# Kernel tuning notes

Hardware: AMD Instinct MI355X
Metric: run time of the kernel (lower is better)

## Reference

```python
import math
import jax
import jax.numpy as jnp
from jax import lax

D_MODEL = 2048
BATCH = 1
SEQ = 8192
DEPTH = 4
DEC_BATCH = 1
DEC_SEQ = 16384

N_EVEN = (DEPTH + 1) // 2
N_ODD = DEPTH // 2
EPS = 1e-6
Q_BLOCK = 128
GRID_W = 64
N_MEM = 256
D_FF = 5632

S5_WIDTH = D_MODEL // 2
S5_GROUP = 16
S5_GROUPS = S5_WIDTH // S5_GROUP
S5_STATE = 64
S5_DT_MIN = 1e-3
S5_DT_MAX = 1e-1
S5_LAMBDA_RE_MAX = -1e-4

DIFF_WIDTH = D_MODEL - S5_WIDTH
DIFF_HEAD = 64
DIFF_HEADS = DIFF_WIDTH // (2 * DIFF_HEAD)
DIFF_VHEAD = 2 * DIFF_HEAD
DIFF_SUBLN_EPS = 1e-5
EVEN_IN = S5_WIDTH + 3 * DIFF_WIDTH

GQA_HEAD = 128
GQA_HEADS = D_MODEL // GQA_HEAD
GQA_KV_HEADS = 4
GQA_GROUP = GQA_HEADS // GQA_KV_HEADS
ODD_IN = (GQA_HEADS + 2 * GQA_KV_HEADS) * GQA_HEAD
ROPE_AXIS = GQA_HEAD // 2
ROPE_THETA = 10000.0

X_HEADS = 4
X_HEAD = D_MODEL // X_HEADS


def rmsnorm(x, g, eps=EPS):
    xf = x.astype(jnp.float32)
    y = xf * lax.rsqrt(jnp.mean(xf * xf, axis=-1, keepdims=True) + eps)
    return (y * g.astype(jnp.float32)).astype(x.dtype)


def swiglu(h, w_gu, w_down):
    g, u = jnp.split(h @ w_gu, 2, axis=-1)
    return (jax.nn.silu(g) * u) @ w_down


def alibi_slopes(n):
    return jnp.asarray([2.0 ** (-8.0 * (i + 1) / n) for i in range(n)], dtype=jnp.float32)


def s5_combine(e1, e2):
    a1r, a1i, b1r, b1i = e1
    a2r, a2i, b2r, b2i = e2
    ar = a2r * a1r - a2i * a1i
    ai = a2r * a1i + a2i * a1r
    br = a2r * b1r - a2i * b1i + b2r
    bi = a2r * b1i + a2i * b1r + b2i
    return (ar, ai, br, bi)


def s5_mixer(u, lam_re, lam_im, log_dt, b_re, b_im, c_re, c_im, d_skip, glu_w, glu_b):
    bsz, L, _ = u.shape
    uf = u.astype(jnp.float32).reshape(bsz, L, S5_GROUPS, S5_GROUP)
    y = d_skip.astype(jnp.float32).reshape(S5_GROUPS, S5_GROUP) * uf
    for direction in range(2):
        lr = jnp.minimum(lam_re[direction].astype(jnp.float32), S5_LAMBDA_RE_MAX)
        li = lam_im[direction].astype(jnp.float32)
        dt = jnp.exp(log_dt[direction].astype(jnp.float32))[:, None]
        mag = jnp.exp(lr * dt)
        ab_re = mag * jnp.cos(li * dt)
        ab_im = mag * jnp.sin(li * dt)
        nr = ab_re - 1.0
        den = lr * lr + li * li
        f_re = ((nr * lr + ab_im * li) / den)[..., None]
        f_im = ((ab_im * lr - nr * li) / den)[..., None]
        br = b_re[direction].astype(jnp.float32)
        bi = b_im[direction].astype(jnp.float32)
        bb_re = f_re * br - f_im * bi
        bb_im = f_re * bi + f_im * br
        bu_re = jnp.einsum('blgh,gph->blgp', uf, bb_re)
        bu_im = jnp.einsum('blgh,gph->blgp', uf, bb_im)
        a_re = jnp.broadcast_to(ab_re, bu_re.shape)
        a_im = jnp.broadcast_to(ab_im, bu_im.shape)
        _, _, x_re, x_im = lax.associative_scan(
            s5_combine, (a_re, a_im, bu_re, bu_im), reverse=(direction == 1), axis=1)
        cr = c_re[direction].astype(jnp.float32)
        ci = c_im[direction].astype(jnp.float32)
        y = y + jnp.einsum('blgp,ghp->blgh', x_re, cr) - jnp.einsum('blgp,ghp->blgh', x_im, ci)
    y = y.reshape(bsz, L, S5_WIDTH).astype(u.dtype)
    g = jax.nn.gelu(y)
    return g * jax.nn.sigmoid(g @ glu_w + glu_b)


def diff_attention(q, k, v, lam, lambda_init, subln_g):
    bsz, H, _, L, d = q.shape
    nb = L // Q_BLOCK
    slopes = alibi_slopes(H)
    kpos = jnp.arange(L, dtype=jnp.int32)
    scale = d ** -0.5
    qb = q.reshape(bsz, H, 2, nb, Q_BLOCK, d).transpose(3, 0, 1, 2, 4, 5)
    starts = jnp.arange(nb, dtype=jnp.int32) * Q_BLOCK

    def block(args):
        qi, s0 = args
        qpos = s0 + jnp.arange(Q_BLOCK, dtype=jnp.int32)
        dist = jnp.abs(qpos[:, None] - kpos[None, :]).astype(jnp.float32)
        bias = -slopes[:, None, None] * dist
        s = jnp.einsum('bhmqd,bhmkd->bhmqk', qi, k,
                       preferred_element_type=jnp.float32) * scale + bias[None, :, None]
        p = jax.nn.softmax(s, axis=-1)
        a = p[:, :, 0] - lam * p[:, :, 1]
        return jnp.einsum('bhqk,bhke->bhqe', a.astype(v.dtype), v)

    o = lax.map(block, (qb, starts))
    o = o.transpose(1, 2, 0, 3, 4).reshape(bsz, H, L, 2 * d)
    return rmsnorm(o, subln_g, eps=DIFF_SUBLN_EPS) * (1.0 - lambda_init)


def even_mixer(h, w_in, w_out, lam_re, lam_im, log_dt, b_re, b_im, c_re, c_im, d_skip,
               glu_w, glu_b, lq1, lk1, lq2, lk2, subln_g, layer_idx):
    bsz, L, _ = h.shape
    z = h @ w_in
    u, q, k, v = jnp.split(z, [S5_WIDTH, S5_WIDTH + DIFF_WIDTH, S5_WIDTH + 2 * DIFF_WIDTH], axis=-1)
    ya = s5_mixer(u, lam_re, lam_im, log_dt, b_re, b_im, c_re, c_im, d_skip, glu_w, glu_b)
    q = q.reshape(bsz, L, DIFF_HEADS, 2, DIFF_HEAD).transpose(0, 2, 3, 1, 4)
    k = k.reshape(bsz, L, DIFF_HEADS, 2, DIFF_HEAD).transpose(0, 2, 3, 1, 4)
    v = v.reshape(bsz, L, DIFF_HEADS, DIFF_VHEAD).transpose(0, 2, 1, 3)
    lambda_init = 0.8 - 0.6 * math.exp(-0.3 * layer_idx)
    lam = (jnp.exp(jnp.sum(lq1.astype(jnp.float32) * lk1.astype(jnp.float32)))
           - jnp.exp(jnp.sum(lq2.astype(jnp.float32) * lk2.astype(jnp.float32))) + lambda_init)
    yb = diff_attention(q, k, v, lam, lambda_init, subln_g)
    yb = yb.transpose(0, 2, 1, 3).reshape(bsz, L, DIFF_WIDTH)
    return jnp.concatenate([ya, yb.astype(ya.dtype)], axis=-1) @ w_out


def axial_rope_tables(L):
    rows = L // GRID_W
    r = jnp.repeat(jnp.arange(rows, dtype=jnp.float32), GRID_W)
    c = jnp.tile(jnp.arange(GRID_W, dtype=jnp.float32), rows)
    inv = ROPE_THETA ** (-jnp.arange(0, ROPE_AXIS, 2, dtype=jnp.float32) / ROPE_AXIS)
    ang = jnp.stack([r[:, None] * inv, c[:, None] * inv], axis=1)
    return jnp.cos(ang), jnp.sin(ang)


def apply_axial_rope(x, cos, sin):
    xs = x.astype(jnp.float32).reshape(x.shape[:-1] + (2, 2, ROPE_AXIS // 2))
    x1 = xs[..., 0, :]
    x2 = xs[..., 1, :]
    o1 = x1 * cos - x2 * sin
    o2 = x2 * cos + x1 * sin
    return jnp.stack([o1, o2], axis=-2).reshape(x.shape).astype(x.dtype)


def gqa_attention(q, k, v):
    bsz, hk, g, L, d = q.shape
    nb = L // Q_BLOCK
    scale = d ** -0.5
    qb = q.reshape(bsz, hk, g, nb, Q_BLOCK, d).transpose(3, 0, 1, 2, 4, 5)

    def block(qi):
        s = jnp.einsum('bhgqd,bhkd->bhgqk', qi, k, preferred_element_type=jnp.float32) * scale
        p = jax.nn.softmax(s, axis=-1)
        return jnp.einsum('bhgqk,bhkd->bhgqd', p.astype(v.dtype), v)

    o = lax.map(block, qb)
    return o.transpose(1, 2, 3, 0, 4, 5).reshape(bsz, hk, g, L, d)


def odd_mixer(h, w_in, w_out, q_g, k_g, cos, sin):
    bsz, L, _ = h.shape
    z = h @ w_in
    q, k, v = jnp.split(z, [GQA_HEADS * GQA_HEAD, (GQA_HEADS + GQA_KV_HEADS) * GQA_HEAD], axis=-1)
    q = rmsnorm(q.reshape(bsz, L, GQA_HEADS, GQA_HEAD), q_g).transpose(0, 2, 1, 3)
    k = rmsnorm(k.reshape(bsz, L, GQA_KV_HEADS, GQA_HEAD), k_g).transpose(0, 2, 1, 3)
    v = v.reshape(bsz, L, GQA_KV_HEADS, GQA_HEAD).transpose(0, 2, 1, 3)
    q = apply_axial_rope(q, cos, sin).reshape(bsz, GQA_KV_HEADS, GQA_GROUP, L, GQA_HEAD)
    k = apply_axial_rope(k, cos, sin)
    o = gqa_attention(q, k, v)
    o = o.transpose(0, 3, 1, 2, 4).reshape(bsz, L, D_MODEL)
    return o @ w_out


def cross_attention(h, m, w_q, w_kv, w_o):
    bsz, L, _ = h.shape
    n = m.shape[1]
    q = (h @ w_q).reshape(bsz, L, X_HEADS, X_HEAD)
    k, v = jnp.split(m @ w_kv, 2, axis=-1)
    k = k.reshape(bsz, n, X_HEADS, X_HEAD)
    v = v.reshape(bsz, n, X_HEADS, X_HEAD)
    s = jnp.einsum('blhd,bnhd->bhln', q, k, preferred_element_type=jnp.float32) * (X_HEAD ** -0.5)
    p = jax.nn.softmax(s, axis=-1)
    o = jnp.einsum('bhln,bnhd->blhd', p.astype(v.dtype), v).reshape(bsz, L, D_MODEL)
    return o @ w_o


def encoder(x, mem, p):
    L = x.shape[1]
    cos, sin = axial_rope_tables(L)
    for l in range(DEPTH):
        x = x + 0.5 * swiglu(rmsnorm(x, p['ffn1_norm'][l]), p['ffn1_w_gu'][l], p['ffn1_w_down'][l])
        h = rmsnorm(x, p['mix_norm'][l])
        if l % 2 == 0:
            e = l // 2
            x = x + even_mixer(h, p['even_w_in'][e], p['even_w_out'][e],
                               p['s5_lambda_re'][e], p['s5_lambda_im'][e], p['s5_log_dt'][e],
                               p['s5_b_re'][e], p['s5_b_im'][e], p['s5_c_re'][e], p['s5_c_im'][e],
                               p['s5_d'][e], p['s5_glu_w'][e], p['s5_glu_b'][e],
                               p['diff_lambda_q1'][e], p['diff_lambda_k1'][e],
                               p['diff_lambda_q2'][e], p['diff_lambda_k2'][e],
                               p['diff_subln'][e], l)
        else:
            o = l // 2
            x = x + odd_mixer(h, p['odd_w_in'][o], p['odd_w_out'][o],
                              p['gqa_q_norm'][o], p['gqa_k_norm'][o], cos, sin)
        x = x + cross_attention(rmsnorm(x, p['cross_norm'][l]), rmsnorm(mem, p['mem_norm'][l]),
                                p['cross_w_q'][l], p['cross_w_kv'][l], p['cross_w_o'][l])
        x = x + 0.5 * swiglu(rmsnorm(x, p['ffn2_norm'][l]), p['ffn2_w_gu'][l], p['ffn2_w_down'][l])
    return rmsnorm(x, p['final_norm'])


def _dense(k, shape, fan_in):
    return jax.random.normal(k, shape, jnp.float32) * (fan_in ** -0.5)


# ... rest of the reference not shown
```

## Files before the change

### kernel.hip

```cpp
#include <hip/hip_runtime.h>
#include <cstdio>
#include <cstdint>

#define GAS __attribute__((address_space(1)))
#define LAS __attribute__((address_space(3)))
typedef unsigned short bf16_t;
typedef short bf16x8 __attribute__((ext_vector_type(8)));
typedef short s16x4 __attribute__((ext_vector_type(4)));
typedef float f32x2 __attribute__((ext_vector_type(2)));
typedef float f32x4 __attribute__((ext_vector_type(4)));
typedef float f32x8 __attribute__((ext_vector_type(8)));
typedef float f32x16 __attribute__((ext_vector_type(16)));
typedef unsigned u32x2 __attribute__((ext_vector_type(2)));
typedef unsigned u32x4 __attribute__((ext_vector_type(4)));
typedef GAS unsigned gu32;
#define RLX_AGENT __ATOMIC_RELAXED, __HIP_MEMORY_SCOPE_AGENT
#define LDS_WAIT() asm volatile("s_waitcnt lgkmcnt(0)" ::: "memory")
#define VM_WAIT() asm volatile("s_waitcnt vmcnt(0)" ::: "memory")
#define SBAR() __builtin_amdgcn_sched_barrier(0)

__device__ __forceinline__ unsigned cvt_pk_bf16(float lo, float hi) { unsigned r; asm volatile("v_cvt_pk_bf16_f32 %0, %1, %2" : "=v"(r) : "v"(lo), "v"(hi)); return r; }
__device__ __forceinline__ float bf2f(unsigned short b) { return __uint_as_float(((unsigned)b) << 16); }
__device__ __forceinline__ float bflo(unsigned w) { return __uint_as_float(w << 16); }
__device__ __forceinline__ float bfhi(unsigned w) { return __uint_as_float(w & 0xffff0000u); }
// ... 700 lines not shown
    { float* rope = (float*)(WSP(WS_MISC) + MISC_ROPE); const int gt = F.bid * NTHREADS + F.tid;
      if (gt < 256 * 32) { const int pos = gt >> 5, i = gt & 31; const float inv = powf(10000.0f, -(float)(2 * i) / 64.0f); float sn, cs; sincosf((float)pos * inv, &sn, &cs); rope[gt * 2] = cs; rope[gt * 2 + 1] = sn; }
      if (gt < 2) { float s1 = 0.f, s2 = 0.f; for (int q = 0; q < 64; ++q) { s1 += F.in[I_LQ1][gt * 64 + q] * F.in[I_LK1][gt * 64 + q]; s2 += F.in[I_LQ2][gt * 64 + q] * F.in[I_LK2][gt * 64 + q]; }
          const float linit = 0.8f - 0.6f * expf(-0.3f * (float)(2 * gt)); ((float*)(WSP(WS_MISC) + MISC_LAM))[gt * 2] = expf(s1) - expf(s2) + linit; ((float*)(WSP(WS_MISC) + MISC_LAM))[gt * 2 + 1] = linit; } }
}
__device__ __forceinline__ void s5_precompute_phase(const Frame& F) {
    for (int w = F.G - 1 - F.bid; w < 2 * S5G; w += F.G) s5_precompute_group(F, w / S5G, w % S5G);
}

#ifndef GQA_SDEPTH
#define GQA_SDEPTH 1
#endif
#ifndef DIFF_SDEPTH
#define DIFF_SDEPTH 1
#endif
#ifndef ATT_SETPRIO
#define ATT_SETPRIO 0
#endif
#if ATT_SETPRIO
#define ATT_PRIO(x) __builtin_amdgcn_s_setprio(x)
#else
#define ATT_PRIO(x) do {} while (0)
#endif
namespace att {
constexpr int NW = 8, QBLK = 32, KVBLK = 64, DV = 128;
constexpr float THR = 8.f;
__device__ __forceinline__ int crow(int r, int hi) { return (r & 3) + 8 * (r >> 2) + 4 * hi; }
template <int DQK> __device__ __forceinline__ int kswz(int row, int colB) { if (DQK == 128) return row * 256 + (colB ^ ((row & 7) << 4)); else return row * 128 + (colB ^ (((row >> 1) & 7) << 4)); }
__device__ __forceinline__ int v_st(int k, int c) { const int kk = (k & ~0xC) | ((k & 4) << 1) | ((k & 8) >> 1); return ((kk >> 3) * 4 + (c >> 5)) * 512 + ((kk & 7) * 32 + (c & 31)) * 2; }
__device__ __forceinline__ int v_rd_base(int lane) { return ((lane & 3) << 3) | (((lane >> 2) & 3) << 6) | (((lane >> 4) & 1) << 5) | (((lane >> 5) & 1) << 8); }
constexpr int v_rd_off(int d0, int ks, int half) { return d0 * 512 + ks * 4096 + half * 2048; }
template <int OFF> __device__ __forceinline__ s16x4 tr_read(int vb) { s16x4 r; asm volatile("ds_read_b64_tr_b16 %0, %1 offset:%2" : "=&v"(r) : "v"(vb), "i"(OFF) : "memory"); return r; }
template <int D0> __device__ __forceinline__ void pv_one(f32x16& od, int vb, bf16x8 pa0, bf16x8 pa1, bf16x8 pa2, bf16x8 pa3) {
  const s16x4 l0 = tr_read<v_rd_off(D0, 0, 0)>(vb), h0 = tr_read<v_rd_off(D0, 0, 1)>(vb), l1 = tr_read<v_rd_off(D0, 1, 0)>(vb), h1 = tr_read<v_rd_off(D0, 1, 1)>(vb);
  const s16x4 l2 = tr_read<v_rd_off(D0, 2, 0)>(vb), h2 = tr_read<v_rd_off(D0, 2, 1)>(vb), l3 = tr_read<v_rd_off(D0, 3, 0)>(vb), h3 = tr_read<v_rd_off(D0, 3, 1)>(vb);
  asm volatile("s_waitcnt lgkmcnt(0)" ::: "memory"); SBAR();
#define PK(L, H) (bf16x8){L[0], L[1], L[2], L[3], H[0], H[1], H[2], H[3]}
  ATT_PRIO(1);
  od = __builtin_amdgcn_mfma_f32_32x32x16_bf16(pa0, PK(l0, h0), od, 0, 0, 0);
  od = __builtin_amdgcn_mfma_f32_32x32x16_bf16(pa1, PK(l1, h1), od, 0, 0, 0);
  od = __builtin_amdgcn_mfma_f32_32x32x16_bf16(pa2, PK(l2, h2), od, 0, 0, 0);
  od = __builtin_amdgcn_mfma_f32_32x32x16_bf16(pa3, PK(l3, h3), od, 0, 0, 0);
  ATT_PRIO(0);
#undef PK
}
__device__ __forceinline__ void pv_d0(f32x16* o, int vb, bf16x8 pa0, bf16x8 pa1, bf16x8 pa2, bf16x8 pa3) {
  pv_one<0>(o[0], vb, pa0, pa1, pa2, pa3); pv_one<1>(o[1], vb, pa0, pa1, pa2, pa3); pv_one<2>(o[2], vb, pa0, pa1, pa2, pa3); pv_one<3>(o[3], vb, pa0, pa1, pa2, pa3);
}
template <int DQK> struct Cst { static constexpr float SCALE = DQK == 128 ? 0.088388347648318440f : 0.125f; static constexpr float C = SCALE * 1.4426950408889634f; };

template <int DQK>
__device__ __forceinline__ void partialSM(f32x16& p0, f32x16& p1, float& m_reg, float& mn, float& alpha) {
  constexpr float C = Cst<DQK>::C, SCALE = Cst<DQK>::SCALE;
  float pmax = p0[0];
#pragma unroll
  for (int r = 1; r < 16; ++r) pmax = fmaxf(pmax, p0[r]);
#pragma unroll
  for (int r = 0; r < 16; ++r) pmax = fmaxf(pmax, p1[r]);
  { auto rr = __builtin_amdgcn_permlane32_swap(__float_as_uint(pmax), __float_as_uint(pmax), false, false);
    pmax = fmaxf(__uint_as_float(rr[0]), __uint_as_float(rr[1])); }
  if (__builtin_expect(__all(pmax - m_reg <= THR / SCALE), 1)) { mn = m_reg; alpha = 1.f; }
  else { mn = fmaxf(m_reg, pmax); alpha = __builtin_amdgcn_exp2f((m_reg - mn) * C); m_reg = mn; }
  const float mnC = -mn * C;
#pragma unroll
  for (int r = 0; r < 16; ++r) p0[r] = fmaf(p0[r], C, mnC);
#pragma unroll
  for (int r = 0; r < 16; ++r) p1[r] = fmaf(p1[r], C, mnC);
#pragma unroll
  for (int r = 0; r < 16; ++r) p0[r] = __builtin_amdgcn_exp2f(p0[r]);
}
__device__ __forceinline__ void finishSM(f32x16& p0, f32x16& p1, float alpha, float& l_reg, bf16x8& pa0, bf16x8& pa1, bf16x8& pa2, bf16x8& pa3) {
#pragma unroll
  for (int r = 0; r < 16; ++r) p1[r] = __builtin_amdgcn_exp2f(p1[r]);
  float ps = 0;
#pragma unroll
  for (int r = 0; r < 16; ++r) ps += p0[r];
// ... 6 lines not shown
    unsigned b0 = cvt_pk_bf16(P[BASE + 4], P[BASE + 5]), b1 = cvt_pk_bf16(P[BASE + 6], P[BASE + 7]);                              \
    auto r0 = __builtin_amdgcn_permlane32_swap(a0, b0, false, false); auto r1 = __builtin_amdgcn_permlane32_swap(a1, b1, false, false); \
    u32x4 w = {r0[0], r1[0], r0[1], r1[1]}; OUT = *reinterpret_cast<bf16x8*>(&w); } while (0)
  PK4(p0, 0, pa0); PK4(p0, 8, pa1); PK4(p1, 0, pa2); PK4(p1, 8, pa3);
#undef PK4
}
template <int DQK, bool ALIBI>
__device__ __forceinline__ void qkt(f32x16& p0, f32x16& p1, const char* Ks, const bf16x8* qr, int r32, int hi, float dq, float sl) {
  if (ALIBI) {
    float dh = dq - (float)(4 * hi); asm volatile("" : "+v"(dh));
#pragma unroll
    for (int r = 0; r < 16; ++r) { const float c = (float)((r & 3) + 8 * (r >> 2)); p0[r] = -sl * fabsf(dh - c); p1[r] = -sl * fabsf(dh - (c + 32.f)); }
  } else { p0 = f32x16{}; p1 = f32x16{}; }
  ATT_PRIO(1);
#pragma unroll
  for (int d0 = 0; d0 < DQK / 16; ++d0) { const int cb = (d0 * 16 + hi * 8) * 2;
    const bf16x8 b0 = *reinterpret_cast<const bf16x8*>(Ks + kswz<DQK>(r32, cb));
    const bf16x8 b1 = *reinterpret_cast<const bf16x8*>(Ks + kswz<DQK>(32 + r32, cb));
    p0 = __builtin_amdgcn_mfma_f32_32x32x16_bf16(b0, qr[d0], p0, 0, 0, 0);
    p1 = __builtin_amdgcn_mfma_f32_32x32x16_bf16(b1, qr[d0], p1, 0, 0, 0); }
  ATT_PRIO(0);
}

template <int DQK, bool ALIBI, int SDEPTH, int LDKV>
__device__ __forceinline__ void attn_pass(const bf16_t* __restrict__ Qw, const bf16_t* __restrict__ Kh, const bf16_t* __restrict__ Vh, int seq, char* lds, f32x16 (&o)[4], float qpos, float sl, int tid) {
  constexpr int SHM_V = KVBLK * DV * 2, SHM_K = KVBLK * DQK * 2;
  const int wid = tid >> 6, lane = tid & 63, r32 = lane & 31, hi = lane >> 5;
  char* V_lds = lds; char* K_lds = lds + 2 * SHM_V;
  float* ws = (float*)(lds + 2 * SHM_V + 2 * SHM_K) + wid * 64; float* li_l = ws; float* al_l = ws + 32;
  float m_reg = -1e30f, l_reg = 0; bf16x8 qr[DQK / 16];
#pragma unroll
  for (int d0 = 0; d0 < 4; ++d0) o[d0] = f32x16{};
#pragma unroll
  for (int d0 = 0; d0 < DQK / 16; ++d0) qr[d0] = *reinterpret_cast<const bf16x8*>(Qw + d0 * 16);
  const int sr = tid >> 4, sc = (tid & 15) * 8, vst0 = v_st(sr, sc), vst1 = v_st(32 + sr, sc);
  const int kr = DQK == 128 ? sr : (tid >> 3), kc = DQK == 128 ? sc : (tid & 7) * 8;
  const int vb0 = (int)(uintptr_t)V_lds + v_rd_base(lane);
  struct { bf16x8 vs0, vs1, ks0, ks1; } sr_[SDEPTH];
#define SLOAD(i, k0) do { sr_[i].vs0 = *(const bf16x8*)(Vh + (size_t)((k0) + sr) * LDKV + sc); sr_[i].vs1 = *(const bf16x8*)(Vh + (size_t)((k0) + 32 + sr) * LDKV + sc); \
    sr_[i].ks0 = *(const bf16x8*)(Kh + (size_t)((k0) + kr) * LDKV + kc); if (DQK == 128) sr_[i].ks1 = *(const bf16x8*)(Kh + (size_t)((k0) + 32 + kr) * LDKV + kc); } while (0)
#define SWRITE(b, i) do { *(bf16x8*)(V_lds + (b) * SHM_V + vst0) = sr_[i].vs0; *(bf16x8*)(V_lds + (b) * SHM_V + vst1) = sr_[i].vs1; \
    *(bf16x8*)(K_lds + (b) * SHM_K + kswz<DQK>(kr, kc * 2)) = sr_[i].ks0; if (DQK == 128) *(bf16x8*)(K_lds + (b) * SHM_K + kswz<DQK>(32 + kr, kc * 2)) = sr_[i].ks1; } while (0)
#define SWAIT() do { if (SDEPTH == 1) asm volatile("s_waitcnt vmcnt(0)" ::: "memory"); else if (DQK == 128) asm volatile("s_waitcnt vmcnt(4)" ::: "memory"); else asm volatile("s_waitcnt vmcnt(3)" ::: "memory"); } while (0)
#define RESC(a) do { if (__any((a) < 1.f)) { if (hi == 0) al_l[r32] = (a); asm volatile("s_waitcnt lgkmcnt(0)" ::: "memory"); \
    _Pragma("unroll") for (int d = 0; d < 4; ++d) _Pragma("unroll") for (int r = 0; r < 16; ++r) o[d][r] *= al_l[crow(r, hi)]; } } while (0)
  f32x16 pA0, pA1, pB0, pB1; float mnA, mnB, alA, alB; bf16x8 pa0, pa1, pa2, pa3; const int NT = seq / KVBLK;
  constexpr int SE = 0, SO = SDEPTH - 1;
  SLOAD(SE, 0); asm volatile("s_waitcnt vmcnt(0)" ::: "memory"); SWRITE(0, SE); __syncthreads();
  qkt<DQK, ALIBI>(pA0, pA1, K_lds, qr, r32, hi, qpos, sl); partialSM<DQK>(pA0, pA1, m_reg, mnA, alA);
  SLOAD(SO, KVBLK); if (SDEPTH == 2) { if (2 < NT) SLOAD(SE, 2 * KVBLK); }
  SWAIT(); SWRITE(1, SO); __syncthreads();
  _Pragma("unroll 1") for (int j = 1; j + 1 < NT; j += 2) {
    SBAR(); qkt<DQK, ALIBI>(pB0, pB1, K_lds + SHM_K, qr, r32, hi, qpos - (float)(j * KVBLK), sl);
    finishSM(pA0, pA1, alA, l_reg, pa0, pa1, pa2, pa3); SBAR();
    SLOAD(SO, (j + SDEPTH) * KVBLK); SBAR();
    pv_d0(o, vb0, pa0, pa1, pa2, pa3); partialSM<DQK>(pB0, pB1, m_reg, mnB, alB);
    __syncthreads(); SWAIT(); SWRITE(0, SE);
    RESC(alB); __syncthreads();
    SBAR(); qkt<DQK, ALIBI>(pA0, pA1, K_lds, qr, r32, hi, qpos - (float)((j + 1) * KVBLK), sl);
    finishSM(pB0, pB1, alB, l_reg, pa0, pa1, pa2, pa3); SBAR();
    if (SDEPTH == 1 || j + 3 < NT) SLOAD(SE, (j + 1 + SDEPTH) * KVBLK); SBAR();
    pv_d0(o, vb0 + SHM_V, pa0, pa1, pa2, pa3); partialSM<DQK>(pA0, pA1, m_reg, mnA, alA);
    __syncthreads(); SWAIT(); SWRITE(1, SO);
    RESC(alA); __syncthreads();
  }
  SBAR(); qkt<DQK, ALIBI>(pB0, pB1, K_lds + SHM_K, qr, r32, hi, qpos - (float)((NT - 1) * KVBLK), sl);
  finishSM(pA0, pA1, alA, l_reg, pa0, pa1, pa2, pa3); SBAR();
  pv_d0(o, vb0, pa0, pa1, pa2, pa3); partialSM<DQK>(pB0, pB1, m_reg, mnB, alB);
  __syncthreads(); RESC(alB);
  finishSM(pB0, pB1, alB, l_reg, pa0, pa1, pa2, pa3); SBAR();
  pv_d0(o, vb0 + SHM_V, pa0, pa1, pa2, pa3);
  if (hi == 0) li_l[r32] = l_reg; asm volatile("s_waitcnt lgkmcnt(0)" ::: "memory");
#pragma unroll
  for (int r = 0; r < 16; ++r) { const float rl = __builtin_amdgcn_rcpf(li_l[crow(r, hi)]);
#pragma unroll
    for (int d0 = 0; d0 < 4; ++d0) o[d0][r] *= rl; }
#undef SLOAD
#undef SWRITE
#undef SWAIT
#undef RESC
}
template <int DQK, bool ALIBI, int LDKV>
__device__ __forceinline__ void attn_pass3(const bf16_t* __restrict__ Qw, const bf16_t* __restrict__ Kh, const bf16_t* __restrict__ Vh, int seq, char* lds, f32x16 (&o)[4], float qpos, float sl, int tid) {
  constexpr int SHM_V = KVBLK * DV * 2, SHM_K = KVBLK * DQK * 2;
  const int wid = tid >> 6, lane = tid & 63, r32 = lane & 31, hi = lane >> 5;
  char* V_lds = lds; char* K_lds = lds + 3 * SHM_V;
  float* ws = (float*)(lds + 3 * SHM_V + 3 * SHM_K) + wid * 64; float* li_l = ws; float* al_l = ws + 32;
  float m_reg = -1e30f, l_reg = 0; bf16x8 qr[DQK / 16];
#pragma unroll
  for (int d0 = 0; d0 < 4; ++d0) o[d0] = f32x16{};
#pragma unroll
  for (int d0 = 0; d0 < DQK / 16; ++d0) qr[d0] = *reinterpret_cast<const bf16x8*>(Qw + d0 * 16);
  const int sr = tid >> 4, sc = (tid & 15) * 8, vst0 = v_st(sr, sc), vst1 = v_st(32 + sr, sc);
  const int kr = DQK == 128 ? sr : (tid >> 3), kc = DQK == 128 ? sc : (tid & 7) * 8;
  const int vb0 = (int)(uintptr_t)V_lds + v_rd_base(lane);
  bf16x8 vs0, vs1, ks0, ks1;
#define SLOAD(k0) do { vs0 = *(const bf16x8*)(Vh + (size_t)((k0) + sr) * LDKV + sc); vs1 = *(const bf16x8*)(Vh + (size_t)((k0) + 32 + sr) * LDKV + sc); \
    ks0 = *(const bf16x8*)(Kh + (size_t)((k0) + kr) * LDKV + kc); if (DQK == 128) ks1 = *(const bf16x8*)(Kh + (size_t)((k0) + 32 + kr) * LDKV + kc); } while (0)
#define SWRITE(b) do { *(bf16x8*)(V_lds + (b) * SHM_V + vst0) = vs0; *(bf16x8*)(V_lds + (b) * SHM_V + vst1) = vs1; \
    *(bf16x8*)(K_lds + (b) * SHM_K + kswz<DQK>(kr, kc * 2)) = ks0; if (DQK == 128) *(bf16x8*)(K_lds + (b) * SHM_K + kswz<DQK>(32 + kr, kc * 2)) = ks1; } while (0)
#define RESC(a) do { if (__any((a) < 1.f)) { if (hi == 0) al_l[r32] = (a); asm volatile("s_waitcnt lgkmcnt(0)" ::: "memory"); \
    _Pragma("unroll") for (int d = 0; d < 4; ++d) _Pragma("unroll") for (int r = 0; r < 16; ++r) o[d][r] *= al_l[crow(r, hi)]; } } while (0)
  f32x16 pA0, pA1, pB0, pB1; float mnA, mnB, alA, alB; bf16x8 pa0, pa1, pa2, pa3; const int NT = seq / KVBLK;
  __syncthreads();
  SLOAD(0); asm volatile("s_waitcnt vmcnt(0)" ::: "memory"); SWRITE(0);
  SLOAD(KVBLK); asm volatile("s_waitcnt vmcnt(0)" ::: "memory"); SWRITE(1);
  if (2 < NT) SLOAD(2 * KVBLK);
  __syncthreads();
  qkt<DQK, ALIBI>(pA0, pA1, K_lds, qr, r32, hi, qpos, sl); partialSM<DQK>(pA0, pA1, m_reg, mnA, alA);
  int s0 = 0, s1 = 1, s2 = 2;
#define ITER(PC0, PC1, mnC, alC, PP0, PP1, alP, t, DO_WRITE, DO_LOAD) do { \
    if (DO_WRITE) { asm volatile("s_waitcnt vmcnt(0)" ::: "memory"); SWRITE(s2); } \
    SBAR(); qkt<DQK, ALIBI>(PC0, PC1, K_lds + s1 * SHM_K, qr, r32, hi, qpos - (float)((t) * KVBLK), sl); \
    finishSM(PP0, PP1, alP, l_reg, pa0, pa1, pa2, pa3); SBAR(); \
    if (DO_LOAD) SLOAD(((t) + 2) * KVBLK); SBAR(); \
    pv_d0(o, vb0 + s0 * SHM_V, pa0, pa1, pa2, pa3); partialSM<DQK>(PC0, PC1, m_reg, mnC, alC); \
    RESC(alC); __syncthreads(); \
    { const int t_ = s0; s0 = s1; s1 = s2; s2 = t_; } } while (0)
  _Pragma("unroll 1") for (int t = 1; t + 2 < NT; t += 2) {
    ITER(pB0, pB1, mnB, alB, pA0, pA1, alA, t, true, true);
    ITER(pA0, pA1, mnA, alA, pB0, pB1, alB, t + 1, true, (t + 3 < NT));
  }
  ITER(pB0, pB1, mnB, alB, pA0, pA1, alA, NT - 1, false, false);
  finishSM(pB0, pB1, alB, l_reg, pa0, pa1, pa2, pa3); SBAR();
  pv_d0(o, vb0 + s0 * SHM_V, pa0, pa1, pa2, pa3);
  if (hi == 0) li_l[r32] = l_reg; asm volatile("s_waitcnt lgkmcnt(0)" ::: "memory");
#pragma unroll
  for (int r = 0; r < 16; ++r) { const float rl = __builtin_amdgcn_rcpf(li_l[crow(r, hi)]);
#pragma unroll
    for (int d0 = 0; d0 < 4; ++d0) o[d0][r] *= rl; }
#undef ITER
#undef SLOAD
#undef SWRITE
#undef RESC
}
}

__device__ __forceinline__ void gqa_attn_phase(const Frame& F) {
    const bf16_t* Z = (const bf16_t*)POOLP(PL_Z); bf16_t* CAT = (bf16_t*)POOLP(PL_CAT);
    constexpr int NU_S = 16 * (T_S / 256), NU = NU_S + 16 * (T_P / 256);
    for (int L = F.bid; L < NU; L += F.G) {
        int tid = threadIdx.x; asm volatile("" : "+v"(tid));
        const int lane = tid & 63, r32 = lane & 31, hi = lane >> 5, wid = tid >> 6;
        int seq, head, qb;
        if (L < NU_S) { const int x = L & 7, r = L >> 3, kvh = x & 3, half = x >> 2; seq = 1; head = kvh * 4 + (r & 3); qb = half * 32 + (r >> 2); }
        else { const int Lp = L - NU_S, x = Lp & 7, r = Lp >> 3, kvh = x & 3, half = x >> 2; seq = 0; head = kvh * 4 + (r & 3); qb = half * 16 + (r >> 2); }
        const int t0 = seq ? T_P : 0, slen = seq ? T_S : T_P, kvh = head >> 2;
        const bf16_t* Qw = Z + (size_t)(t0 + qb * 256 + wid * 32 + r32) * ZLD + head * 128 + hi * 8;
        const bf16_t* Kh = Z + (size_t)t0 * ZLD + 2048 + kvh * 128; const bf16_t* Vh = Z + (size_t)t0 * ZLD + 2560 + kvh * 128;
        f32x16 o[4];
        att::attn_pass<128, false, GQA_SDEPTH, ZLD>(Qw, Kh, Vh, slen, F.ldsg, o, 0.f, 0.f, tid);
        bf16_t* Ow = CAT + (size_t)(t0 + qb * 256 + wid * 32) * DM + head * 128;
#pragma unroll
        for (int r = 0; r < 16; ++r) { const int orow = att::crow(r, hi);
#pragma unroll
            for (int d0 = 0; d0 < 4; ++d0) Ow[(size_t)orow * DM + d0 * 32 + r32] = f2bf(o[d0][r]); }
    }
}

__device__ __forceinline__ void qk_bound_pass(const Frame& F, int e) {
    const bf16_t* Z = (const bf16_t*)POOLP(PL_Z); unsigned* ctl = (unsigned*)WSP(WS_CTL) + CW_QKB + e * 64;
    const int gw = F.bid * NWAVES + F.wave, NGW = F.G * NWAVES, lane = F.lane;
    float mx[2][2] = {{0.f, 0.f}, {0.f, 0.f}};
    for (int t = gw; t < TT; t += NGW) {
        const bf16_t* row = Z + (size_t)t * ZLD + lane * 16;
#pragma unroll
        for (int qk = 0; qk < 2; ++qk) { const u32x4 a = *(const u32x4*)(row + qk * 1024), b = *(const u32x4*)(row + qk * 1024 + 8);
            float s = bflo(a.x) * bflo(a.x) + bfhi(a.x) * bfhi(a.x) + bflo(a.y) * bflo(a.y) + bfhi(a.y) * bfhi(a.y) + bflo(a.z) * bflo(a.z) + bfhi(a.z) * bfhi(a.z) + bflo(a.w) * bflo(a.w) + bfhi(a.w) * bfhi(a.w)
                    + bflo(b.x) * bflo(b.x) + bfhi(b.x) * bfhi(b.x) + bflo(b.y) * bflo(b.y) + bfhi(b.y) * bfhi(b.y) + bflo(b.z) * bflo(b.z) + bfhi(b.z) * bfhi(b.z) + bflo(b.w) * bflo(b.w) + bfhi(b.w) * bfhi(b.w);
            s += __shfl_xor(s, 1); s += __shfl_xor(s, 2);
            if (t < T_P) mx[0][qk] = fmaxf(mx[0][qk], s); else mx[1][qk] = fmaxf(mx[1][qk], s); }
    }
    LAS float* red = (LAS float*)F.lds;
    if ((lane & 3) == 0) {
#pragma unroll
        for (int sq = 0; sq < 2; ++sq)
#pragma unroll
            for (int qk = 0; qk < 2; ++qk) red[(F.wave * 4 + sq * 2 + qk) * 16 + (lane >> 2)] = mx[sq][qk]; }
    LDS_WAIT(); __syncthreads();
// ... 7 lines not shown
__device__ __forceinline__ void diff_attn_phase(const Frame& F, int e, int rep = 0) {
    const bf16_t* Z = (const bf16_t*)POOLP(PL_Z); bf16_t* CAT = (bf16_t*)POOLP(PL_CAT); float* ST = (float*)POOLP(PL_STASH);
    const float lam = ((const float*)(WSP(WS_MISC) + MISC_LAM))[e * 2], linit = ((const float*)(WSP(WS_MISC) + MISC_LAM))[e * 2 + 1];
    const float* sg = F.in[I_SUBLN] + e * 128;
    unsigned* ctl = (unsigned*)WSP(WS_CTL); const unsigned* qkb = ctl + CW_QKB + e * 64; unsigned* qctr = ctl + CW_QUEUE + e * 64 + rep * 256;
    constexpr int NU = 8 * (T_S / 256) + 8 * (T_P / 256);
    LAS int* uslot = (LAS int*)(F.lds + RING_BYTES + 64);
    for (;;) {
        __syncthreads();
        if (threadIdx.x == 0) *uslot = (int)__hip_atomic_fetch_add(qctr, 1u, RLX_AGENT);
        LDS_WAIT(); __syncthreads();
        const int u = __builtin_amdgcn_readfirstlane(*uslot);
        if (u >= NU) break;
        int tid = threadIdx.x; asm volatile("" : "+v"(tid));
        const int lane = tid & 63, r32 = lane & 31, hi = lane >> 5, wid = tid >> 6;
        f32x4* st = (f32x4*)ST + ((size_t)F.bid * NTHREADS + tid) * 16;
        const int head = 7 - u / 96, rr = u % 96, seq = rr < 64 ? 1 : 0, qb = seq ? rr : rr - 64;
        const int t0 = seq ? T_P : 0, slen = seq ? T_S : T_P;
        const float slope = exp2f(-(float)(head + 1)), sl = slope * 8.0f;
        const bf16_t* Vh = Z + (size_t)t0 * ZLD + 2048 + head * 128;
        f32x16 o[4];
        for (int m = 0; m < 2; ++m) {
            const float q2 = __uint_as_float(__hip_atomic_load(qkb + (seq * 2 + 0) * 16 + head * 2 + m, RLX_AGENT)), k2 = __uint_as_float(__hip_atomic_load(qkb + (seq * 2 + 1) * 16 + head * 2 + m, RLX_AGENT));
            const float Bnd = 0.25f * sqrtf(q2 * k2) + 32.0f;
            float Wf = Bnd / slope; if (!(Wf < (float)slen)) Wf = (float)slen;
            const int W = (int)Wf + 1;
            int tlo = (qb * 256 - W) >> 6; if (tlo < 0) tlo = 0;
            int thi = (qb * 256 + 256 + W + 63) >> 6; if (thi > slen / 64) thi = slen / 64;
            if ((thi - tlo) & 1) { if (thi < slen / 64) ++thi; else --tlo; }
            tlo = __builtin_amdgcn_readfirstlane(tlo); thi = __builtin_amdgcn_readfirstlane(thi);
            const float qpos = (float)(qb * 256 + wid * 32 + r32 - tlo * 64);
            const bf16_t* Qw = Z + (size_t)(t0 + qb * 256 + wid * 32 + r32) * ZLD + head * 128 + m * 64 + hi * 8;
            const bf16_t* Kh = Z + (size_t)(t0 + tlo * 64) * ZLD + 1024 + head * 128 + m * 64;
            att::attn_pass<64, true, DIFF_SDEPTH, ZLD>(Qw, Kh, Vh + (size_t)(tlo * 64) * ZLD, (thi - tlo) * 64, F.ldsg, o, qpos, sl, tid);
            if (m == 0) {
#pragma unroll
                for (int d0 = 0; d0 < 4; ++d0)
#pragma unroll
                    for (int q = 0; q < 4; ++q) st[d0 * 4 + q] = (f32x4){o[d0][4 * q], o[d0][4 * q + 1], o[d0][4 * q + 2], o[d0][4 * q + 3]};
            }
        }
        float ss[16];
#pragma unroll
        for (int r = 0; r < 16; ++r) ss[r] = 0.f;
#pragma unroll
        for (int d0 = 0; d0 < 4; ++d0) {
#pragma unroll
            for (int q = 0; q < 4; ++q) { const f32x4 s4 = st[d0 * 4 + q];
#pragma unroll
                for (int i = 0; i < 4; ++i) { const int r = 4 * q + i; const float a = s4[i] - lam * o[d0][r]; o[d0][r] = a; ss[r] += a * a; } }
            asm volatile("" ::: "memory"); }
#pragma unroll
        for (int r = 0; r < 16; ++r) { float s = ss[r]; s += __shfl_xor(s, 1); s += __shfl_xor(s, 2); s += __shfl_xor(s, 4); s += __shfl_xor(s, 8); s += __shfl_xor(s, 16);
            ss[r] = (1.0f - linit) / sqrtf(s * (1.f / 128.f) + SUBLN_EPS); }
        bf16_t* Ow = CAT + (size_t)(t0 + qb * 256 + wid * 32) * DM + 1024 + head * 128;
#pragma unroll
        for (int d0 = 0; d0 < 4; ++d0) { const float gcol = sg[d0 * 32 + r32];
// ... 82 lines not shown
                    pg8::gemm_phase(F.lds, S5K2, S5K1, S5K1, S, E, F.tid);
                    qk_bound_pass(F, eo); ENDPH(pb + 4);
                }
                if (PH(pb + 5)) { s5_scan_phase(F, eo); ENDPH(pb + 5); }
                if (PH(pb + 6)) {
                    auto S = make_sched(F, POOLP(PL_UX), S5K2, WSP(WS_TG + (size_t)eo * 64 * SZ_TG), S5K2, NCH, S5K1, S5G, ZLin{(size_t)NCH * S5K2 * 2, SZ_TG});
                    EpiS5Out E{(bf16_t*)POOLP(PL_GB)};
                    pg8::gemm_phase(F.lds, S5K2, S5K2, S5K2, S, E, F.tid); ENDPH(pb + 6);
                }
                if (PH(pb + 7)) {
                    auto S = make_sched(F, POOLP(PL_GB), S5W, WSP(WS_GLU + (size_t)eo * SZ_GLU), S5W, TT, S5W, 1, ZNone{});
                    EpiGlu E{(const bf16_t*)POOLP(PL_GB), F.in[I_GLUB] + eo * S5W, (bf16_t*)POOLP(PL_CAT)};
                    pg8::gemm_phase(F.lds, S5W, S5W, S5W, S, E, F.tid);
                    if (!PH(pb + 8)) ENDPH(pb + 7);
                }
                if (PH(pb + 8)) { diff_attn_phase(F, eo, rep); ENDPH(pb + 8); }
            } else {
                if (PH(pb + 3)) {
                    auto S = make_sched(F, WSP(WS_HB), DM, WSP(WS_WINO + (size_t)eo * SZ_WINO), DM, TT, ODD_IN, 1, ZNone{});
                    EpiBf16<1> E{(bf16_t*)POOLP(PL_Z), ZLD, 0, 0, 0, nullptr, F.ws, F.lds};
                    pg8::gemm_phase(F.lds, DM, DM, DM, S, E, F.tid); ENDPH(pb + 3);
                }
                if (PH(pb + 4)) { qk_prep_phase(F, eo); ENDPH(pb + 4); }
                if (PH(pb + 5)) { gqa_attn_phase(F); ENDPH(pb + 5); }
            }
            if (PH(pb + 9)) {
                auto S = make_sched(F, POOLP(PL_CAT), DM, even ? WSP(WS_WOUTE + (size_t)eo * SZ_SQ) : WSP(WS_WOUTO + (size_t)eo * SZ_SQ), DM, TT, DM, 1, ZNone{});
                    { EpiResidNorm E{RSCALE(1.0f), F.ws, (LAS float*)(F.lds + EXCH_OFF)}; pg8::gemm_phase(F.lds, DM, DM, DM, S, E, F.tid); }
                ENDPH(pb + 9);
            }
            if (PH(pb + 11)) {
                auto S = make_sched(F, WSP(WS_HB), DM, WSP(WS_KF + (size_t)l * 2 * SZ_KF), DM, TT, 1024, 1, ZNone{}); S.split = T_P / 256; S.bseq = SZ_KF;
                EpiCrossSm E{F.ws, (LAS f32x2*)(F.lds + EXCH_OFF), F.lds};
                pg8::gemm_phase(F.lds, DM, DM, DM, S, E, F.tid);
                ENDPH(pb + 11);
            }
            if (PH(pb + 13)) {
                auto S = make_sched(F, POOLP(PL_CP), 1024, WSP(WS_VWT + (size_t)l * 2 * SZ_KF), 1024, TT, DM, 1, ZNone{}); S.split = T_P / 256; S.bseq = SZ_KF;
                EpiResidNorm E{RSCALE(1.0f), F.ws, (LAS float*)(F.lds + EXCH_OFF)};
                    pg8::gemm_phase(F.lds, 1024, 1024, 1024, S, E, F.tid); ENDPH(pb + 13);
            }
        }
        if (hl == 7 && PH(pb + 14)) { final_norm_phase(F, F.in[I_FINN]); ENDPH(pb + 14); }
    }
#undef PH
#undef ENDPH
}

#ifndef MK_PER_PHASE
#define MK_PER_PHASE 0
#endif
extern "C" void kernel_launch(void* const* d_in, const int* in_sizes, int n_in, void* d_out, int out_size, void* d_ws, size_t ws_size, hipStream_t stream) {
    static int grid = 0;
    if (grid == 0) {
        if (n_in != N_IN || out_size != TT * DM || ws_size < WS_END) { fprintf(stderr, "kernel_launch: unexpected shapes: n_in %d out %d ws %zu (need %zu)\n", n_in, out_size, ws_size, (size_t)WS_END); grid = -1; return; }
        int dev = 0, cus = 0, per_cu = 0;
        if (hipGetDevice(&dev) != hipSuccess || hipDeviceGetAttribute(&cus, hipDeviceAttributeMultiprocessorCount, dev) != hipSuccess) { grid = -1; return; }
        if (hipFuncSetAttribute((const void*)fwd_kernel, hipFuncAttributeMaxDynamicSharedMemorySize, LDS_BYTES) != hipSuccess) { fprintf(stderr, "kernel_launch: hipFuncSetAttribute failed\n"); grid = -1; return; }
        if (hipOccupancyMaxActiveBlocksPerMultiprocessor(&per_cu, (const void*)fwd_kernel, NTHREADS, LDS_BYTES) != hipSuccess || per_cu < 1) { fprintf(stderr, "kernel_launch: occupancy query says %d\n", per_cu); (void)hipGetLastError(); grid = -1; return; }
        grid = cus;
    }
    if (grid < 0) return;
    (void)hipMemsetAsync((char*)d_ws + WS_CTL, 0, CTL_BYTES, stream);
    Args a{};
    for (int i = 0; i < N_IN; ++i) a.in[i] = (const float*)d_in[i];
    a.out = (float*)d_out; a.ws = (unsigned char*)d_ws; a.pad = 0;
#if MK_PER_PHASE
    int li = 0;
    for (int p = 0; p < PH_END; ++p) { if (!phase_exists(p)) continue; a.ph_lo = p; a.ph_hi = p + 1; a.li = li++; a.pad = 0;
        hipLaunchKernelGGL(fwd_kernel, dim3(grid), dim3(NTHREADS), LDS_BYTES, stream, a);
#ifdef PROBE_K
        { const int kind = p < PH_BASE ? 100 + p : (p - PH_BASE) % PH_PER;
          if (kind == PROBE_K) for (int r = 1; r <= PROBE_REPS; ++r) { a.pad = r; hipLaunchKernelGGL(fwd_kernel, dim3(grid), dim3(NTHREADS), LDS_BYTES, stream, a); } }
#endif
    }
#else
    a.ph_lo = 0; a.ph_hi = PH_END; a.li = 0;
    hipLaunchKernelGGL(fwd_kernel, dim3(grid), dim3(NTHREADS), LDS_BYTES, stream, a);
#endif
    const hipError_t le = hipPeekAtLastError();
    if (le != hipSuccess) fprintf(stderr, "kernel_launch: launch failed: %s\n", hipGetErrorName(le));
}
```

Baseline: 22.61 ms.

## Use fixed softmax reference bound in attention to skip running-max tracking

Computes a per-head upper bound on attention logits from the q/k RMS-norm gains (GQA) or the q/k norm products (differential attention). When that bound is small enough to avoid exp overflow or underflow, it is used as a fixed softmax max, which removes the per-tile row-max reduction, cross-lane swap and output rescaling. Otherwise it falls back to the online-max path. It also shrinks the control-area memset in fused-launch mode. The fixed reference can lose precision when actual logits sit far below the bound, and the smaller memset assumes the control region that needs clearing fits in 32 KB.

```diff
diff --git a/kernel.hip b/kernel.hip
--- a/kernel.hip
+++ b/kernel.hip
@@ -746,6 +746,10 @@
 #else
 #define ATT_PRIO(x) do {} while (0)
 #endif
+#ifndef FIXREF_LIMIT_GQA
+#define FIXREF_LIMIT_GQA 40.0f
+#define FIXREF_LIMIT_DIFF 20.0f
+#endif
 namespace att {
 constexpr int NW = 8, QBLK = 32, KVBLK = 64, DV = 128;
 constexpr float THR = 8.f;
@@ -773,9 +777,17 @@
 }
 template <int DQK> struct Cst { static constexpr float SCALE = DQK == 128 ? 0.088388347648318440f : 0.125f; static constexpr float C = SCALE * 1.4426950408889634f; };
 
-template <int DQK>
-__device__ __forceinline__ void partialSM(f32x16& p0, f32x16& p1, float& m_reg, float& mn, float& alpha) {
+template <int DQK, bool FIXED>
+__device__ __forceinline__ void partialSM(f32x16& p0, f32x16& p1, float& m_reg, float& mn, float& alpha, const float mfix) {
   constexpr float C = Cst<DQK>::C, SCALE = Cst<DQK>::SCALE;
+  if (FIXED) { mn = mfix; alpha = 1.f; const float mnC0 = -mfix * C;
+#pragma unroll
+    for (int r = 0; r < 16; ++r) p0[r] = fmaf(p0[r], C, mnC0);
+#pragma unroll
+    for (int r = 0; r < 16; ++r) p1[r] = fmaf(p1[r], C, mnC0);
+#pragma unroll
+    for (int r = 0; r < 16; ++r) p0[r] = __builtin_amdgcn_exp2f(p0[r]);
+    return; }
   float pmax = p0[0];
 #pragma unroll
   for (int r = 1; r < 16; ++r) pmax = fmaxf(pmax, p0[r]);
@@ -828,8 +840,8 @@
   ATT_PRIO(0);
 }
 
-template <int DQK, bool ALIBI, int SDEPTH, int LDKV>
-__device__ __forceinline__ void attn_pass(const bf16_t* __restrict__ Qw, const bf16_t* __restrict__ Kh, const bf16_t* __restrict__ Vh, int seq, char* lds, f32x16 (&o)[4], float qpos, float sl, int tid) {
+template <int DQK, bool ALIBI, int SDEPTH, int LDKV, bool FIXED>
+__device__ __forceinline__ void attn_pass(const bf16_t* __restrict__ Qw, const bf16_t* __restrict__ Kh, const bf16_t* __restrict__ Vh, int seq, char* lds, f32x16 (&o)[4], float qpos, float sl, int tid, const float mfix) {
   constexpr int SHM_V = KVBLK * DV * 2, SHM_K = KVBLK * DQK * 2;
   const int wid = tid >> 6, lane = tid & 63, r32 = lane & 31, hi = lane >> 5;
   char* V_lds = lds; char* K_lds = lds + 2 * SHM_V;
@@ -848,31 +860,31 @@
 #define SWRITE(b, i) do { *(bf16x8*)(V_lds + (b) * SHM_V + vst0) = sr_[i].vs0; *(bf16x8*)(V_lds + (b) * SHM_V + vst1) = sr_[i].vs1; \
     *(bf16x8*)(K_lds + (b) * SHM_K + kswz<DQK>(kr, kc * 2)) = sr_[i].ks0; if (DQK == 128) *(bf16x8*)(K_lds + (b) * SHM_K + kswz<DQK>(32 + kr, kc * 2)) = sr_[i].ks1; } while (0)
 #define SWAIT() do { if (SDEPTH == 1) asm volatile("s_waitcnt vmcnt(0)" ::: "memory"); else if (DQK == 128) asm volatile("s_waitcnt vmcnt(4)" ::: "memory"); else asm volatile("s_waitcnt vmcnt(3)" ::: "memory"); } while (0)
-#define RESC(a) do { if (__any((a) < 1.f)) { if (hi == 0) al_l[r32] = (a); asm volatile("s_waitcnt lgkmcnt(0)" ::: "memory"); \
+#define RESC(a) do { if (!FIXED && __any((a) < 1.f)) { if (hi == 0) al_l[r32] = (a); asm volatile("s_waitcnt lgkmcnt(0)" ::: "memory"); \
     _Pragma("unroll") for (int d = 0; d < 4; ++d) _Pragma("unroll") for (int r = 0; r < 16; ++r) o[d][r] *= al_l[crow(r, hi)]; } } while (0)
   f32x16 pA0, pA1, pB0, pB1; float mnA, mnB, alA, alB; bf16x8 pa0, pa1, pa2, pa3; const int NT = seq / KVBLK;
   constexpr int SE = 0, SO = SDEPTH - 1;
   SLOAD(SE, 0); asm volatile("s_waitcnt vmcnt(0)" ::: "memory"); SWRITE(0, SE); __syncthreads();
-  qkt<DQK, ALIBI>(pA0, pA1, K_lds, qr, r32, hi, qpos, sl); partialSM<DQK>(pA0, pA1, m_reg, mnA, alA);
+  qkt<DQK, ALIBI>(pA0, pA1, K_lds, qr, r32, hi, qpos, sl); partialSM<DQK, FIXED>(pA0, pA1, m_reg, mnA, alA, mfix);
   SLOAD(SO, KVBLK); if (SDEPTH == 2) { if (2 < NT) SLOAD(SE, 2 * KVBLK); }
   SWAIT(); SWRITE(1, SO); __syncthreads();
   _Pragma("unroll 1") for (int j = 1; j + 1 < NT; j += 2) {
     SBAR(); qkt<DQK, ALIBI>(pB0, pB1, K_lds + SHM_K, qr, r32, hi, qpos - (float)(j * KVBLK), sl);
     finishSM(pA0, pA1, alA, l_reg, pa0, pa1, pa2, pa3); SBAR();
     SLOAD(SO, (j + SDEPTH) * KVBLK); SBAR();
-    pv_d0(o, vb0, pa0, pa1, pa2, pa3); partialSM<DQK>(pB0, pB1, m_reg, mnB, alB);
+    pv_d0(o, vb0, pa0, pa1, pa2, pa3); partialSM<DQK, FIXED>(pB0, pB1, m_reg, mnB, alB, mfix);
     __syncthreads(); SWAIT(); SWRITE(0, SE);
     RESC(alB); __syncthreads();
     SBAR(); qkt<DQK, ALIBI>(pA0, pA1, K_lds, qr, r32, hi, qpos - (float)((j + 1) * KVBLK), sl);
     finishSM(pB0, pB1, alB, l_reg, pa0, pa1, pa2, pa3); SBAR();
     if (SDEPTH == 1 || j + 3 < NT) SLOAD(SE, (j + 1 + SDEPTH) * KVBLK); SBAR();
-    pv_d0(o, vb0 + SHM_V, pa0, pa1, pa2, pa3); partialSM<DQK>(pA0, pA1, m_reg, mnA, alA);
+    pv_d0(o, vb0 + SHM_V, pa0, pa1, pa2, pa3); partialSM<DQK, FIXED>(pA0, pA1, m_reg, mnA, alA, mfix);
     __syncthreads(); SWAIT(); SWRITE(1, SO);
     RESC(alA); __syncthreads();
   }
   SBAR(); qkt<DQK, ALIBI>(pB0, pB1, K_lds + SHM_K, qr, r32, hi, qpos - (float)((NT - 1) * KVBLK), sl);
   finishSM(pA0, pA1, alA, l_reg, pa0, pa1, pa2, pa3); SBAR();
-  pv_d0(o, vb0, pa0, pa1, pa2, pa3); partialSM<DQK>(pB0, pB1, m_reg, mnB, alB);
+  pv_d0(o, vb0, pa0, pa1, pa2, pa3); partialSM<DQK, FIXED>(pB0, pB1, m_reg, mnB, alB, mfix);
   __syncthreads(); RESC(alB);
   finishSM(pB0, pB1, alB, l_reg, pa0, pa1, pa2, pa3); SBAR();
   pv_d0(o, vb0 + SHM_V, pa0, pa1, pa2, pa3);
@@ -886,8 +898,8 @@
 #undef SWAIT
 #undef RESC
 }
-template <int DQK, bool ALIBI, int LDKV>
-__device__ __forceinline__ void attn_pass3(const bf16_t* __restrict__ Qw, const bf16_t* __restrict__ Kh, const bf16_t* __restrict__ Vh, int seq, char* lds, f32x16 (&o)[4], float qpos, float sl, int tid) {
+template <int DQK, bool ALIBI, int LDKV, bool FIXED>
+__device__ __forceinline__ void attn_pass3(const bf16_t* __restrict__ Qw, const bf16_t* __restrict__ Kh, const bf16_t* __restrict__ Vh, int seq, char* lds, f32x16 (&o)[4], float qpos, float sl, int tid, const float mfix) {
   constexpr int SHM_V = KVBLK * DV * 2, SHM_K = KVBLK * DQK * 2;
   const int wid = tid >> 6, lane = tid & 63, r32 = lane & 31, hi = lane >> 5;
   char* V_lds = lds; char* K_lds = lds + 3 * SHM_V;
@@ -905,7 +917,7 @@
     ks0 = *(const bf16x8*)(Kh + (size_t)((k0) + kr) * LDKV + kc); if (DQK == 128) ks1 = *(const bf16x8*)(Kh + (size_t)((k0) + 32 + kr) * LDKV + kc); } while (0)
 #define SWRITE(b) do { *(bf16x8*)(V_lds + (b) * SHM_V + vst0) = vs0; *(bf16x8*)(V_lds + (b) * SHM_V + vst1) = vs1; \
     *(bf16x8*)(K_lds + (b) * SHM_K + kswz<DQK>(kr, kc * 2)) = ks0; if (DQK == 128) *(bf16x8*)(K_lds + (b) * SHM_K + kswz<DQK>(32 + kr, kc * 2)) = ks1; } while (0)
-#define RESC(a) do { if (__any((a) < 1.f)) { if (hi == 0) al_l[r32] = (a); asm volatile("s_waitcnt lgkmcnt(0)" ::: "memory"); \
+#define RESC(a) do { if (!FIXED && __any((a) < 1.f)) { if (hi == 0) al_l[r32] = (a); asm volatile("s_waitcnt lgkmcnt(0)" ::: "memory"); \
     _Pragma("unroll") for (int d = 0; d < 4; ++d) _Pragma("unroll") for (int r = 0; r < 16; ++r) o[d][r] *= al_l[crow(r, hi)]; } } while (0)
   f32x16 pA0, pA1, pB0, pB1; float mnA, mnB, alA, alB; bf16x8 pa0, pa1, pa2, pa3; const int NT = seq / KVBLK;
   __syncthreads();
@@ -913,14 +925,14 @@
   SLOAD(KVBLK); asm volatile("s_waitcnt vmcnt(0)" ::: "memory"); SWRITE(1);
   if (2 < NT) SLOAD(2 * KVBLK);
   __syncthreads();
-  qkt<DQK, ALIBI>(pA0, pA1, K_lds, qr, r32, hi, qpos, sl); partialSM<DQK>(pA0, pA1, m_reg, mnA, alA);
+  qkt<DQK, ALIBI>(pA0, pA1, K_lds, qr, r32, hi, qpos, sl); partialSM<DQK, FIXED>(pA0, pA1, m_reg, mnA, alA, mfix);
   int s0 = 0, s1 = 1, s2 = 2;
 #define ITER(PC0, PC1, mnC, alC, PP0, PP1, alP, t, DO_WRITE, DO_LOAD) do { \
     if (DO_WRITE) { asm volatile("s_waitcnt vmcnt(0)" ::: "memory"); SWRITE(s2); } \
     SBAR(); qkt<DQK, ALIBI>(PC0, PC1, K_lds + s1 * SHM_K, qr, r32, hi, qpos - (float)((t) * KVBLK), sl); \
     finishSM(PP0, PP1, alP, l_reg, pa0, pa1, pa2, pa3); SBAR(); \
     if (DO_LOAD) SLOAD(((t) + 2) * KVBLK); SBAR(); \
-    pv_d0(o, vb0 + s0 * SHM_V, pa0, pa1, pa2, pa3); partialSM<DQK>(PC0, PC1, m_reg, mnC, alC); \
+    pv_d0(o, vb0 + s0 * SHM_V, pa0, pa1, pa2, pa3); partialSM<DQK, FIXED>(PC0, PC1, m_reg, mnC, alC, mfix); \
     RESC(alC); __syncthreads(); \
     { const int t_ = s0; s0 = s1; s1 = s2; s2 = t_; } } while (0)
   _Pragma("unroll 1") for (int t = 1; t + 2 < NT; t += 2) {
@@ -942,9 +954,14 @@
 }
 }
 
-__device__ __forceinline__ void gqa_attn_phase(const Frame& F) {
+__device__ __forceinline__ void gqa_attn_phase(const Frame& F, int o) {
     const bf16_t* Z = (const bf16_t*)POOLP(PL_Z); bf16_t* CAT = (bf16_t*)POOLP(PL_CAT);
     constexpr int NU_S = 16 * (T_S / 256), NU = NU_S + 16 * (T_P / 256);
+    float mfix; { const float* qg = F.in[I_QN] + o * 128, *kg = F.in[I_KN] + o * 128; float a = fmaxf(fabsf(qg[F.lane]), fabsf(qg[F.lane + 64])), b = fmaxf(fabsf(kg[F.lane]), fabsf(kg[F.lane + 64]));
+#pragma unroll
+        for (int s = 1; s < 64; s <<= 1) { a = fmaxf(a, __shfl_xor(a, s)); b = fmaxf(b, __shfl_xor(b, s)); }
+        mfix = 128.0f * 1.01f * a * b;
+        if (!(mfix * 0.0883883476f < FIXREF_LIMIT_GQA)) mfix = -1.0f; }
     for (int L = F.bid; L < NU; L += F.G) {
         int tid = threadIdx.x; asm volatile("" : "+v"(tid));
         const int lane = tid & 63, r32 = lane & 31, hi = lane >> 5, wid = tid >> 6;
@@ -954,13 +971,14 @@
         const int t0 = seq ? T_P : 0, slen = seq ? T_S : T_P, kvh = head >> 2;
         const bf16_t* Qw = Z + (size_t)(t0 + qb * 256 + wid * 32 + r32) * ZLD + head * 128 + hi * 8;
         const bf16_t* Kh = Z + (size_t)t0 * ZLD + 2048 + kvh * 128; const bf16_t* Vh = Z + (size_t)t0 * ZLD + 2560 + kvh * 128;
-        f32x16 o[4];
-        att::attn_pass<128, false, GQA_SDEPTH, ZLD>(Qw, Kh, Vh, slen, F.ldsg, o, 0.f, 0.f, tid);
+        f32x16 ov[4];
+        if (mfix >= 0.f) att::attn_pass<128, false, GQA_SDEPTH, ZLD, true>(Qw, Kh, Vh, slen, F.ldsg, ov, 0.f, 0.f, tid, mfix);
+        else att::attn_pass<128, false, GQA_SDEPTH, ZLD, false>(Qw, Kh, Vh, slen, F.ldsg, ov, 0.f, 0.f, tid, mfix);
         bf16_t* Ow = CAT + (size_t)(t0 + qb * 256 + wid * 32) * DM + head * 128;
 #pragma unroll
         for (int r = 0; r < 16; ++r) { const int orow = att::crow(r, hi);
 #pragma unroll
-            for (int d0 = 0; d0 < 4; ++d0) Ow[(size_t)orow * DM + d0 * 32 + r32] = f2bf(o[d0][r]); }
+            for (int d0 = 0; d0 < 4; ++d0) Ow[(size_t)orow * DM + d0 * 32 + r32] = f2bf(ov[d0][r]); }
     }
 }
 
@@ -1014,7 +1032,8 @@
         f32x16 o[4];
         for (int m = 0; m < 2; ++m) {
             const float q2 = __uint_as_float(__hip_atomic_load(qkb + (seq * 2 + 0) * 16 + head * 2 + m, RLX_AGENT)), k2 = __uint_as_float(__hip_atomic_load(qkb + (seq * 2 + 1) * 16 + head * 2 + m, RLX_AGENT));
-            const float Bnd = 0.25f * sqrtf(q2 * k2) + 32.0f;
+            const float qk = sqrtf(q2 * k2) * 1.001f; const float Bnd = 0.25f * qk + 32.0f;
+            const float mfix = (0.125f * qk < FIXREF_LIMIT_DIFF) ? qk : -1.0f;
             float Wf = Bnd / slope; if (!(Wf < (float)slen)) Wf = (float)slen;
             const int W = (int)Wf + 1;
             int tlo = (qb * 256 - W) >> 6; if (tlo < 0) tlo = 0;
@@ -1024,7 +1043,8 @@
             const float qpos = (float)(qb * 256 + wid * 32 + r32 - tlo * 64);
             const bf16_t* Qw = Z + (size_t)(t0 + qb * 256 + wid * 32 + r32) * ZLD + head * 128 + m * 64 + hi * 8;
             const bf16_t* Kh = Z + (size_t)(t0 + tlo * 64) * ZLD + 1024 + head * 128 + m * 64;
-            att::attn_pass<64, true, DIFF_SDEPTH, ZLD>(Qw, Kh, Vh + (size_t)(tlo * 64) * ZLD, (thi - tlo) * 64, F.ldsg, o, qpos, sl, tid);
+            if (mfix >= 0.f) att::attn_pass<64, true, DIFF_SDEPTH, ZLD, true>(Qw, Kh, Vh + (size_t)(tlo * 64) * ZLD, (thi - tlo) * 64, F.ldsg, o, qpos, sl, tid, mfix);
+            else att::attn_pass<64, true, DIFF_SDEPTH, ZLD, false>(Qw, Kh, Vh + (size_t)(tlo * 64) * ZLD, (thi - tlo) * 64, F.ldsg, o, qpos, sl, tid, mfix);
             if (m == 0) {
 #pragma unroll
                 for (int d0 = 0; d0 < 4; ++d0)
@@ -1153,7 +1173,7 @@
                     pg8::gemm_phase(F.lds, DM, DM, DM, S, E, F.tid); ENDPH(pb + 3);
                 }
                 if (PH(pb + 4)) { qk_prep_phase(F, eo); ENDPH(pb + 4); }
-                if (PH(pb + 5)) { gqa_attn_phase(F); ENDPH(pb + 5); }
+                if (PH(pb + 5)) { gqa_attn_phase(F, eo); ENDPH(pb + 5); }
             }
             if (PH(pb + 9)) {
                 auto S = make_sched(F, POOLP(PL_CAT), DM, even ? WSP(WS_WOUTE + (size_t)eo * SZ_SQ) : WSP(WS_WOUTO + (size_t)eo * SZ_SQ), DM, TT, DM, 1, ZNone{});
@@ -1192,7 +1212,11 @@
         grid = cus;
     }
     if (grid < 0) return;
+#if MK_PER_PHASE
     (void)hipMemsetAsync((char*)d_ws + WS_CTL, 0, CTL_BYTES, stream);
+#else
+    (void)hipMemsetAsync((char*)d_ws + WS_CTL, 0, 32768, stream);
+#endif
     Args a{};
     for (int i = 0; i < N_IN; ++i) a.in[i] = (const float*)d_in[i];
     a.out = (float*)d_out; a.ws = (unsigned char*)d_ws; a.pad = 0;
```

Result: faster. 22.14 ms (-2.1%).
